# Kernel tuning notes

Hardware: AMD Instinct MI355X
Metric: run time of the kernel (lower is better)

Reference implementation:

```python
"""Hybrid decoder trunk: 2 layers of a parallel-branch hybrid block.

Per layer (pre-RMSNorm, plain residual adds):
  x += 1/2 * SwiGLU_a(RMSNorm(x))                         (macaron half-step FFN, before mixing)
  h  = RMSNorm(x); P = h @ W_in                           (ONE combined input projection)
  P -> [ret q | ret k | ret v | ret gate | swa q | swa k | swa v | mem q | branch-gate logits]
  branch A: chunkwise retention, 4 heads, per-head decay gamma_h = 1 - 2^(-5-h), xPos-style rotation
  branch B: sliding-window (128) GQA, 16 q heads / 2 kv heads, learned per-head sinks, NoPE, banded blocks
  branch C: cross-attention into 256 memory tokens, 4 heads, NoPE
  y = sum_b sigmoid(gate_b(h)) * (branch_b @ W_up_b);  x += y @ W_o   (ONE output projection)
  x += 1/2 * SwiGLU_b(RMSNorm(x))                         (macaron half-step FFN, after mixing)
Final RMSNorm.
Inputs: x (BATCH, SEQ, D_MODEL) f32, mem (BATCH, MEM_LEN, D_MODEL) f32, per-layer weights stacked on a leading DEPTH axis.
Output: (BATCH, SEQ, D_MODEL).
"""
import jax, jax.numpy as jnp
from jax import lax

D_MODEL = 1024
BATCH = 8
SEQ = 4096
DEPTH = 2

MEM_LEN = 256
EPS = 1e-6
ROPE_BASE = 10000.0
RET_HEADS = 4
RET_DK = 128
RET_DV = 256
RET_CHUNK = 128
SWA_Q_HEADS = 16
SWA_KV_HEADS = 2
SWA_HD = 64
SWA_WINDOW = 128
MEM_HEADS = 4
MEM_HD = 256
D_FF = 2816
N_BRANCH = 3

RET_QK_W = RET_HEADS * RET_DK
RET_V_W = RET_HEADS * RET_DV
SWA_Q_W = SWA_Q_HEADS * SWA_HD
SWA_KV_W = SWA_KV_HEADS * SWA_HD
MEM_Q_W = MEM_HEADS * MEM_HD
SPLITS = [RET_QK_W, RET_QK_W, RET_V_W, RET_V_W, SWA_Q_W, SWA_KV_W, SWA_KV_W, MEM_Q_W, N_BRANCH * D_MODEL]
IN_W = sum(SPLITS)
SPLIT_POINTS = [sum(SPLITS[:i + 1]) for i in range(len(SPLITS) - 1)]
NEG_INF = -1e30


def rmsnorm(x, g):
    xf = x.astype(jnp.float32)
    y = xf * lax.rsqrt(jnp.mean(xf * xf, axis=-1, keepdims=True) + EPS)
    return (y * g.astype(jnp.float32)).astype(x.dtype)


def swiglu(h, w1, w3, w2):
    return (jax.nn.silu(h @ w1) * (h @ w3)) @ w2


def rotary(x):
    S, d = x.shape[1], x.shape[-1]
    half = d // 2
    inv = ROPE_BASE ** (-jnp.arange(half, dtype=jnp.float32) / half)
    ang = jnp.arange(S, dtype=jnp.float32)[:, None] * inv[None, :]
    cos = jnp.cos(ang)[None, :, None, :]
    sin = jnp.sin(ang)[None, :, None, :]
    x1, x2 = x[..., :half], x[..., half:]
    return jnp.concatenate([x1 * cos - x2 * sin, x1 * sin + x2 * cos], axis=-1)


def retention(q, k, v):
    """Chunkwise-recurrent retention. q,k: (B,S,H,dk), v: (B,S,H,dv) -> (B,S,H,dv)."""
    out_dtype = v.dtype
    B, S, H, dk = q.shape
    dv = v.shape[-1]
    C = RET_CHUNK
    N = S // C
    f32 = jnp.float32
    log_g = jnp.log1p(-jnp.power(2.0, -5.0 - jnp.arange(H, dtype=f32)))
    q = rotary(q.astype(f32))
    k = rotary(k.astype(f32)) * (dk ** -0.5)
    v = v.astype(f32)
    qc = q.reshape(B, N, C, H, dk)
    kc = k.reshape(B, N, C, H, dk)
    vc = v.reshape(B, N, C, H, dv)
    i = jnp.arange(C, dtype=f32)
    diff = i[:, None] - i[None, :]
    intra_decay = jnp.where(diff[None] >= 0,
                            jnp.exp(jnp.maximum(diff, 0.0)[None] * log_g[:, None, None]), 0.0)
    s = jnp.einsum('bnchd,bnshd->bnhcs', qc, kc) * intra_decay
    intra = jnp.einsum('bnhcs,bnshe->bnche', s, vc)
    zeta = jnp.exp((C - 1 - i)[:, None] * log_g[None, :])
    xi = jnp.exp((i + 1)[:, None] * log_g[None, :])
    chunk_state = jnp.einsum('bnchd,bnche->bnhde', kc * zeta[..., None], vc)
    g_chunk = jnp.exp(C * log_g)[:, None, None]

    def step(R, st):
        return R * g_chunk + st, R

    _, prev = lax.scan(step, jnp.zeros((B, H, dk, dv), f32), jnp.moveaxis(chunk_state, 1, 0))
    prev = jnp.moveaxis(prev, 0, 1)
    cross = jnp.einsum('bnchd,bnhde->bnche', qc * xi[..., None], prev)
    return (intra + cross).reshape(B, S, H, dv).astype(out_dtype)


def sliding_window_attention(q, k, v, sinks):
    """Causal sliding-window GQA with per-head sinks in banded blocks.
    q: (B,S,Hq,hd), k,v: (B,S,Hkv,hd), sinks: (Hq,) -> (B,S,Hq*hd)."""
    B, S, Hq, hd = q.shape
    Hkv = k.shape[2]
    G = Hq // Hkv
    W = SWA_WINDOW
    N = S // W
    qb = q.reshape(B, N, W, Hkv, G, hd)
    kb = k.reshape(B, N, W, Hkv, hd)
    vb = v.reshape(B, N, W, Hkv, hd)
    pad = ((0, 0), (1, 0), (0, 0), (0, 0), (0, 0))
    kk = jnp.concatenate([jnp.pad(kb, pad)[:, :-1], kb], axis=2)
    vv = jnp.concatenate([jnp.pad(vb, pad)[:, :-1], vb], axis=2)
    s = jnp.einsum('bnqkgd,bnskd->bnkgqs', qb, kk,
                   preferred_element_type=jnp.float32) * (hd ** -0.5)
    qpos = jnp.arange(W)[:, None] + W
    kpos = jnp.arange(2 * W)[None, :]
    rel = qpos - kpos
    band = (rel >= 0) & (rel < W)
    first = (jnp.arange(N) == 0)[:, None, None] & (kpos < W)[None]
    valid = band[None] & ~first
    s = jnp.where(valid[None, :, None, None], s, NEG_INF)
    sink = sinks.astype(jnp.float32).reshape(Hkv, G)[None, None, :, :, None, None]
    m = jnp.maximum(jnp.max(s, axis=-1, keepdims=True), sink)
    p = jnp.exp(s - m)
    p = p / (jnp.sum(p, axis=-1, keepdims=True) + jnp.exp(sink - m))
    o = jnp.einsum('bnkgqs,bnskd->bnqkgd', p.astype(v.dtype), vv)
    return o.reshape(B, S, Hq * hd)


def memory_attention(q, mk, mv):
    """q: (B,S,H,d), mk,mv: (B,M,H,d) -> (B,S,H*d)."""
    B, S, H, d = q.shape
    s = jnp.einsum('bshd,bmhd->bhsm', q, mk, preferred_element_type=jnp.float32) * (d ** -0.5)
    p = jax.nn.softmax(s, axis=-1)
    o = jnp.einsum('bhsm,bmhd->bshd', p.astype(mv.dtype), mv)
    return o.reshape(B, S, H * d)


def setup_inputs(seed: int = 0) -> dict:
    key = jax.random.key(seed)
    ks = jax.random.split(key, 24)
    L, D, F = DEPTH, D_MODEL, D_FF

    def w(k, shape, fan_in):
        return jax.random.normal(k, shape, jnp.float32) * (fan_in ** -0.5)

    def gain(k, shape):
        return 1.0 + 0.02 * jax.random.normal(k, shape, jnp.float32)

    return {
        "x": jax.random.normal(ks[0], (BATCH, SEQ, D), jnp.float32),
        "mem": jax.random.normal(ks[1], (BATCH, MEM_LEN, D), jnp.float32),
        "norm_ffn1": gain(ks[2], (L, D)),
        "ffn1_w1": w(ks[3], (L, D, F), D),
        "ffn1_w3": w(ks[4], (L, D, F), D),
        "ffn1_w2": w(ks[5], (L, F, D), F),
        "norm_mix": gain(ks[6], (L, D)),
        "w_in": w(ks[7], (L, D, IN_W), D),
        "ret_gn": gain(ks[8], (L, RET_V_W)),
        "swa_sinks": 0.5 * jax.random.normal(ks[9], (L, SWA_Q_HEADS), jnp.float32),
        "norm_mem": gain(ks[10], (L, D)),
        "w_mem_kv": w(ks[11], (L, D, 2 * MEM_Q_W), D),
        "w_up_ret": w(ks[12], (L, RET_V_W, D), RET_V_W),
        "w_up_swa": w(ks[13], (L, SWA_Q_W, D), SWA_Q_W),
        "w_up_mem": w(ks[14], (L, MEM_Q_W, D), MEM_Q_W),
        "w_o": w(ks[15], (L, D, D), D),
        "norm_ffn2": gain(ks[16], (L, D)),
        "ffn2_w1": w(ks[17], (L, D, F), D),
        "ffn2_w3": w(ks[18], (L, D, F), D),
        "ffn2_w2": w(ks[19], (L, F, D), F),
        "norm_final": gain(ks[20], (D,)),
    }


def reference(x, mem, norm_ffn1, ffn1_w1, ffn1_w3, ffn1_w2, norm_mix, w_in, ret_gn, swa_sinks,
              norm_mem, w_mem_kv, w_up_ret, w_up_swa, w_up_mem, w_o, norm_ffn2, ffn2_w1,
              ffn2_w3, ffn2_w2, norm_final):
    B, S, D = x.shape
    for l in range(DEPTH):
        h = rmsnorm(x, norm_ffn1[l])
        x = x + 0.5 * swiglu(h, ffn1_w1[l], ffn1_w3[l], ffn1_w2[l])

        h = rmsnorm(x, norm_mix[l])
        proj = h @ w_in[l]
        rq, rk, rv, rg, sq, sk, sv, mq, gl = jnp.split(proj, SPLIT_POINTS, axis=-1)

        ret = retention(rq.reshape(B, S, RET_HEADS, RET_DK),
                        rk.reshape(B, S, RET_HEADS, RET_DK),
                        rv.reshape(B, S, RET_HEADS, RET_DV))
        ret = rmsnorm(ret, ret_gn[l].reshape(RET_HEADS, RET_DV))
        ret = ret.reshape(B, S, RET_V_W) * jax.nn.silu(rg)

        swa = sliding_window_attention(sq.reshape(B, S, SWA_Q_HEADS, SWA_HD),
                                       sk.reshape(B, S, SWA_KV_HEADS, SWA_HD),
                                       sv.reshape(B, S, SWA_KV_HEADS, SWA_HD),
                                       swa_sinks[l])

        mkv = rmsnorm(mem, norm_mem[l]) @ w_mem_kv[l]
        mk, mv = jnp.split(mkv, 2, axis=-1)
        mo = memory_attention(mq.reshape(B, S, MEM_HEADS, MEM_HD),
                              mk.reshape(B, MEM_LEN, MEM_HEADS, MEM_HD),
                              mv.reshape(B, MEM_LEN, MEM_HEADS, MEM_HD))

        gates = jax.nn.sigmoid(gl.reshape(B, S, N_BRANCH, D))
        merged = (gates[:, :, 0] * (ret @ w_up_ret[l])
                  + gates[:, :, 1] * (swa @ w_up_swa[l])
                  + gates[:, :, 2] * (mo @ w_up_mem[l]))
        x = x + merged @ w_o[l]

        h = rmsnorm(x, norm_ffn2[l])
        x = x + 0.5 * swiglu(h, ffn2_w1[l], ffn2_w3[l], ffn2_w2[l])
    return rmsnorm(x, norm_final)
```

## Files before the change

kernel.hip:

```cpp
#include <hip/hip_runtime.h>
#include <hip/hip_cooperative_groups.h>
#include <cstdio>
#include <cstdint>
namespace cg = cooperative_groups;

#ifndef MK_ONE_LAUNCH
#define MK_ONE_LAUNCH 1
#endif

#ifndef DBL_MASK
#define DBL_MASK 0
#endif
#ifndef PHMASK
#define PHMASK 0xffff
#endif
#define LAS __attribute__((address_space(3)))
typedef unsigned short bf16_t;
typedef short bf16x8 __attribute__((ext_vector_type(8)));
typedef short bf16x4 __attribute__((ext_vector_type(4)));
typedef float f32x4 __attribute__((ext_vector_type(4)));
typedef float f32x2 __attribute__((ext_vector_type(2)));
typedef unsigned u32x4 __attribute__((ext_vector_type(4)));
typedef unsigned u32x2 __attribute__((ext_vector_type(2)));

// ... 73 lines not shown
            for (int m = 0; m < 4; ++m) { bf16_t* rowp = O + (size_t)(row0 + ai * HALF + m * 16) * ldc + col0;
                const float rs = rsqrtf(((q4[ai][m].x + q4[ai][m].y) + (q4[ai][m].z + q4[ai][m].w)) * (1.f / 1024.f) + 1e-6f);
#pragma unroll
                for (int bj = 0; bj < 2; ++bj) { const f32x4 v0 = acc[ai][bj][m][0] * rs, v1 = acc[ai][bj][m][1] * rs;
                    u32x4 w; w.x = cvt_pk_bf16(v0[0], v0[1]); w.y = cvt_pk_bf16(v0[2], v0[3]); w.z = cvt_pk_bf16(v1[0], v1[1]); w.w = cvt_pk_bf16(v1[2], v1[3]);
                    *(u32x4*)(rowp + bj * HALF) = w; } }
    }
};
struct EpiSwiglu {
    static constexpr bool PERM = true;
    bf16_t* U; int ldu; const float* ssq;
    __device__ __forceinline__ void operator()(const f32x4 (&acc)[2][2][4][2], const Unit& u, int wr, int wc, int fr, int fq) const {
        const int row0 = u.pm * BM + wr * 64 + fr, col0 = u.pn * 128 + wc * 16 + 4 * fq;
        f32x4 q4[2][4];
#pragma unroll
        for (int ai = 0; ai < 2; ++ai)
#pragma unroll
            for (int m = 0; m < 4; ++m) q4[ai][m] = *(const f32x4*)(ssq + (size_t)(row0 + ai * HALF + m * 16) * 4);
#pragma unroll
        for (int ai = 0; ai < 2; ++ai)
#pragma unroll
            for (int m = 0; m < 4; ++m) { bf16_t* rowp = U + (size_t)(row0 + ai * HALF + m * 16) * ldu + col0;
                const float rs = rsqrtf(((q4[ai][m].x + q4[ai][m].y) + (q4[ai][m].z + q4[ai][m].w)) * (1.f / 1024.f) + 1e-6f);
#pragma unroll
                for (int bj = 0; bj < 2; ++bj) { const f32x4 a = acc[ai][bj][m][0] * rs, b = acc[ai][bj][m][1] * rs;
                    float r[4];
#pragma unroll
                    for (int j = 0; j < 4; ++j) r[j] = a[j] * sigmoidf_(a[j]) * b[j];
                    u32x2 w; w.x = cvt_pk_bf16(r[0], r[1]); w.y = cvt_pk_bf16(r[2], r[3]);
                    *(u32x2*)(rowp + bj * 64) = w; } }
    }
};
struct EpiResid {
    static constexpr bool PERM = false;
    const float* src; float* dst; bf16_t* xb; float* ssq; int ld; float scale; LAS float* red;
    __device__ __forceinline__ void operator()(const f32x4 (&acc)[2][2][4][2], const Unit& u, int wr, int wc, int fr, int fq) const {
        const int row0 = u.pm * BM + wr * 64 + fr, col0 = u.pn * BM + wc * 32 + 4 * fq;
#pragma unroll
        for (int ai = 0; ai < 2; ++ai)
#pragma unroll
            for (int m = 0; m < 4; ++m) { const int row = row0 + ai * HALF + m * 16; const size_t ro = (size_t)row * ld + col0; float ss = 0.f;
#pragma unroll
                for (int bj = 0; bj < 2; ++bj)
#pragma unroll
                    for (int n = 0; n < 2; ++n) { const f32x4 v = *(const f32x4*)(src + ro + bj * HALF + n * 16) + acc[ai][bj][m][n] * scale;
                        *(f32x4*)(dst + ro + bj * HALF + n * 16) = v;
                        *(u32x2*)(xb + ro + bj * HALF + n * 16) = (u32x2){cvt_pk_bf16(v[0], v[1]), cvt_pk_bf16(v[2], v[3])};
                        ss += (v[0] * v[0] + v[1] * v[1]) + (v[2] * v[2] + v[3] * v[3]); }
                ss += __shfl_xor(ss, 16); ss += __shfl_xor(ss, 32);
                if (fq == 0) red[(ai * HALF + wr * 64 + m * 16 + fr) * 4 + wc] = ss; }
        asm volatile("s_waitcnt lgkmcnt(0)" ::: "memory"); __builtin_amdgcn_s_barrier(); asm volatile("" ::: "memory");
        const int t = (wr * 4 + wc) * 64 + fq * 16 + fr;
        if (t < 256) { const f32x4 q = *(const LAS f32x4*)(red + t * 4); ssq[(size_t)(u.pm * BM + t) * 4 + u.pn] = (q.x + q.y) + (q.z + q.w); }
    }
};
struct EpiGate {
    static constexpr bool PERM = true;
    bf16_t* Mg; const bf16_t* gl; int ldg;
    __device__ __forceinline__ void operator()(const f32x4 (&acc)[2][2][4][2], const Unit& u, int wr, int wc, int fr, int fq) const {
        const int row0 = u.pm * BM + wr * 64 + fr, col0 = u.pn * BM + wc * 32 + 8 * fq;
#pragma unroll
        for (int ai = 0; ai < 2; ++ai)
#pragma unroll
            for (int m = 0; m < 4; ++m) { const int row = row0 + ai * HALF + m * 16;
                bf16_t* mp = Mg + (size_t)row * 1024 + col0; const bf16_t* gp = gl + (size_t)row * ldg + u.z * 1024 + col0;
#pragma unroll
                for (int bj = 0; bj < 2; ++bj) { const f32x4 v0 = acc[ai][bj][m][0], v1 = acc[ai][bj][m][1];
                    const u32x4 g = *(const u32x4*)(gp + bj * HALF);
                    u32x4 o = (u32x4){0u, 0u, 0u, 0u};
                    if (u.z > 0) o = *(const u32x4*)(mp + bj * HALF);
                    float r[8];
                    r[0] = bflo(o.x) + sigmoidf_(bflo(g.x)) * v0[0]; r[1] = bfhi(o.x) + sigmoidf_(bfhi(g.x)) * v0[1];
                    r[2] = bflo(o.y) + sigmoidf_(bflo(g.y)) * v0[2]; r[3] = bfhi(o.y) + sigmoidf_(bfhi(g.y)) * v0[3];
                    r[4] = bflo(o.z) + sigmoidf_(bflo(g.z)) * v1[0]; r[5] = bfhi(o.z) + sigmoidf_(bfhi(g.z)) * v1[1];
                    r[6] = bflo(o.w) + sigmoidf_(bflo(g.w)) * v1[2]; r[7] = bfhi(o.w) + sigmoidf_(bfhi(g.w)) * v1[3];
                    u32x4 w; w.x = cvt_pk_bf16(r[0], r[1]); w.y = cvt_pk_bf16(r[2], r[3]); w.z = cvt_pk_bf16(r[4], r[5]); w.w = cvt_pk_bf16(r[6], r[7]);
                    *(u32x4*)(mp + bj * HALF) = w; } }
    }
};
struct EpiMkv {
    static constexpr bool PERM = true;
// ... 90 lines not shown
                for (int m = 0; m < 4; ++m)
#pragma unroll
                    for (int n = 0; n < 2; ++n) acc[a][b][m][n] = (f32x4){0.f, 0.f, 0.f, 0.f};
        cur = nxt; cA = nA; cB = nB; ++ui;
        if (wr == 1) PG8_BAR;
    }
    PG8_WAIT_V(0);
    PG8_BAR;
#undef PG8_SA
#undef PG8_SB
#undef PG8_STAGE
#undef PG8_LDA
#undef PG8_LDB
#undef PG8_MMA
#undef PG8_WAIT_V
#undef PG8_WAIT_L
#undef PG8_BAR
#undef PG8_SCHED
#undef PG8_ABASE
#undef PG8_BBASE
}
}

__device__ __forceinline__ void rms_row_bf16(const float* xrow, const float* g, bf16_t* orow, int lane) {
    const f32x4* xr = (const f32x4*)xrow + lane; const f32x4* gr = (const f32x4*)g + lane;
    f32x4 v[4]; float s = 0.f;
#pragma unroll
    for (int j = 0; j < 4; ++j) { v[j] = xr[64 * j]; s += (v[j].x * v[j].x + v[j].y * v[j].y) + (v[j].z * v[j].z + v[j].w * v[j].w); }
    const float rstd = rsqrtf(wave_sum(s) * (1.f / 1024.f) + 1e-6f);
    u32x2* o8 = (u32x2*)orow + lane;
#pragma unroll
    for (int j = 0; j < 4; ++j) { const f32x4 gg = gr[64 * j]; u32x2 w; w.x = cvt_pk_bf16(v[j].x * rstd * gg.x, v[j].y * rstd * gg.y); w.y = cvt_pk_bf16(v[j].z * rstd * gg.z, v[j].w * rstd * gg.w); o8[64 * j] = w; }
}
__device__ __forceinline__ void rms_row_f32(const float* xrow, const float* g, float* orow, int lane) {
    const f32x4* xr = (const f32x4*)xrow + lane; const f32x4* gr = (const f32x4*)g + lane;
    f32x4 v[4]; float s = 0.f;
#pragma unroll
    for (int j = 0; j < 4; ++j) { v[j] = xr[64 * j]; s += (v[j].x * v[j].x + v[j].y * v[j].y) + (v[j].z * v[j].z + v[j].w * v[j].w); }
    const float rstd = rsqrtf(wave_sum(s) * (1.f / 1024.f) + 1e-6f);
    f32x4* o = (f32x4*)orow + lane;
#pragma unroll
    for (int j = 0; j < 4; ++j) { const f32x4 gg = gr[64 * j]; o[64 * j] = v[j] * rstd * gg; }
}

__device__ __forceinline__ void wt_item(const float* W, int K, int N, bf16_t* WT, int mode, int item, LAS float* scr, int lane, const float* gain) {
    const int nblk = N >> 5, kb = item / nblk, nb = item - kb * nblk, k0 = kb * 64, n0 = nb * 32;
#pragma unroll 16
    for (int i = 0; i < 32; ++i) { const int kk = 2 * i + (lane >> 5); scr[kk * 33 + (lane & 31)] = W[(size_t)(k0 + kk) * N + n0 + (lane & 31)]; }
    asm volatile("s_waitcnt lgkmcnt(0)" ::: "memory");
    const int c = lane & 7;
    f32x4 ga = (f32x4){1.f, 1.f, 1.f, 1.f}, gb = ga;
    if (gain) { ga = *(const f32x4*)(gain + k0 + 8 * c); gb = *(const f32x4*)(gain + k0 + 8 * c + 4); }
#pragma unroll
    for (int j = 0; j < 4; ++j) { const int n = (lane >> 3) + 8 * j, sn = n0 + n; const LAS float* q = scr + (8 * c) * 33 + n;
        const int dr = mode == 0 ? sn : (8 * (sn >> 2) + (sn & 3) + (mode == 2 ? 4 : 0));
        u32x4 o; o.x = cvt_pk_bf16(q[0 * 33] * ga.x, q[1 * 33] * ga.y); o.y = cvt_pk_bf16(q[2 * 33] * ga.z, q[3 * 33] * ga.w); o.z = cvt_pk_bf16(q[4 * 33] * gb.x, q[5 * 33] * gb.y); o.w = cvt_pk_bf16(q[6 * 33] * gb.z, q[7 * 33] * gb.w);
        *(u32x4*)(WT + (size_t)dr * K + k0 + 8 * c) = o; }
    asm volatile("s_waitcnt lgkmcnt(0)" ::: "memory");
}

__device__ __forceinline__ void rot16(const bf16_t* row, const f32x2* tabrow, int jg, float sc, unsigned (&y1)[8], unsigned (&y2)[8]) {
    const u32x4 a0 = *(const u32x4*)(row + jg * 16), a1 = *(const u32x4*)(row + jg * 16 + 8);
    const u32x4 b0 = *(const u32x4*)(row + 64 + jg * 16), b1 = *(const u32x4*)(row + 64 + jg * 16 + 8);
    const unsigned aw[8] = {a0.x, a0.y, a0.z, a0.w, a1.x, a1.y, a1.z, a1.w};
    const unsigned bw[8] = {b0.x, b0.y, b0.z, b0.w, b1.x, b1.y, b1.z, b1.w};
    const f32x4* tp = (const f32x4*)(tabrow + jg * 16);
#pragma unroll
    for (int i = 0; i < 8; ++i) {
        const f32x4 cs = tp[i];
        const float x1a = bflo(aw[i]), x1b = bfhi(aw[i]), x2a = bflo(bw[i]), x2b = bfhi(bw[i]);
        y1[i] = cvt_pk_bf16((x1a * cs.x - x2a * cs.y) * sc, (x1b * cs.z - x2b * cs.w) * sc);
        y2[i] = cvt_pk_bf16((x1a * cs.y + x2a * cs.x) * sc, (x1b * cs.w + x2b * cs.z) * sc);
    }
}

constexpr int RP = 136;

__device__ __forceinline__ void ret_state_item(const bf16_t* proj, const f32x2* tab, float* states, int item, LAS unsigned char* lds, int tid) {
    const int wave = tid >> 6, lane = tid & 63, fr = lane & 15, fq = lane >> 4;
    const int h = item & 3, n = (item >> 2) & 31, bl = item >> 7;
    const size_t tok0 = (size_t)bl * SEQ + n * 128;
    LAS bf16_t* KT = (LAS bf16_t*)lds;
    LAS bf16_t* VT = (LAS bf16_t*)(lds + 128 * RP * 2);
    const float lg = log2g(h);
    {
        const int c = tid >> 2, jg = tid & 3;
        const bf16_t* row = proj + (tok0 + c) * INW + C_RK + h * 128;
        unsigned y1[8], y2[8];
        rot16(row, tab + (size_t)(n * 128 + c) * 64, jg, 0.08838834764831845f * exp2f(-(float)(c + 1) * lg), y1, y2);
#pragma unroll
        for (int i = 0; i < 8; ++i) {
            const int j = jg * 16 + 2 * i;
            KT[(j) * RP + c] = (bf16_t)(y1[i] & 0xffffu); KT[(j + 1) * RP + c] = (bf16_t)(y1[i] >> 16);
            KT[(j + 64) * RP + c] = (bf16_t)(y2[i] & 0xffffu); KT[(j + 65) * RP + c] = (bf16_t)(y2[i] >> 16);
        }
        const bf16_t* vrow = proj + (tok0 + c) * INW + C_RV + h * 256 + jg * 64;
#pragma unroll
        for (int i = 0; i < 8; ++i) {
            const u32x4 v = *(const u32x4*)(vrow + i * 8);
            const unsigned vw[4] = {v.x, v.y, v.z, v.w};
#pragma unroll
            for (int k = 0; k < 4; ++k) { const int e = jg * 64 + i * 8 + 2 * k; VT[e * RP + c] = (bf16_t)(vw[k] & 0xffffu); VT[(e + 1) * RP + c] = (bf16_t)(vw[k] >> 16); }
        }
    }
    __syncthreads();
    f32x4 acc[8][2];
#pragma unroll
    for (int dt = 0; dt < 8; ++dt) { acc[dt][0] = (f32x4){0.f, 0.f, 0.f, 0.f}; acc[dt][1] = (f32x4){0.f, 0.f, 0.f, 0.f}; }
#pragma unroll
    for (int ks = 0; ks < 4; ++ks) {
        bf16x8 bfr[2];
#pragma unroll
        for (int et = 0; et < 2; ++et) bfr[et] = *(const LAS bf16x8*)(VT + (32 * wave + 16 * et + fr) * RP + 32 * ks + 8 * fq);
#pragma unroll
        for (int dt = 0; dt < 8; ++dt) {
            const bf16x8 a = *(const LAS bf16x8*)(KT + (16 * dt + fr) * RP + 32 * ks + 8 * fq);
            acc[dt][0] = mfma16(a, bfr[0], acc[dt][0]); acc[dt][1] = mfma16(a, bfr[1], acc[dt][1]);
        }
    }
    const float gch = exp2f(128.f * lg);
    float* sp = states + (size_t)item * 32768;
#pragma unroll
    for (int et = 0; et < 2; ++et)
#pragma unroll
        for (int dt = 0; dt < 8; ++dt) *(f32x4*)(sp + (size_t)(32 * wave + 16 * et + fr) * 128 + 16 * dt + 4 * fq) = acc[dt][et] * gch;
    __syncthreads();
}

__device__ __forceinline__ void ret_scan(float* states, int gtid, int nthreads, int dry) {
    for (int i = gtid; i < 16 * 8192; i += nthreads) {
        const int bh = i >> 13, off = i & 8191, bl = bh >> 2, h = bh & 3;
        const float g = exp2f(128.f * log2g(h));
        f32x4* p = (f32x4*)(states + ((size_t)(bl * 32) * 4 + h) * 32768) + off;
        f32x4 R = (f32x4){0.f, 0.f, 0.f, 0.f};
        for (int n0 = 0; n0 < 32; n0 += 8) {
            f32x4 s[8];
#pragma unroll
            for (int k = 0; k < 8; ++k) s[k] = p[(size_t)(n0 + k) * 32768];
#pragma unroll
            for (int k = 0; k < 8; ++k) { if (!dry) p[(size_t)(n0 + k) * 32768] = R; R = R * g + s[k]; }
        }
    }
}

__device__ __forceinline__ void ret_out_item(bf16_t* proj, const f32x2* tab, const float* states, const float* gn, int item, LAS unsigned char* lds, int tid, int dry) {
    const int wave = tid >> 6, lane = tid & 63, fr = lane & 15, fq = lane >> 4;
    const int h = item & 3, n = (item >> 2) & 31, bl = item >> 7;
    const size_t tok0 = (size_t)bl * SEQ + n * 128;
    LAS bf16_t* QS = (LAS bf16_t*)lds;
    LAS bf16_t* KS = (LAS bf16_t*)(lds + 128 * RP * 2);
    LAS bf16_t* VT = (LAS bf16_t*)(lds + 2 * 128 * RP * 2);
    LAS float* red = (LAS float*)(lds + 4 * 128 * RP * 2);
    const float lg = log2g(h);
    {
        const int c = tid >> 2, jg = tid & 3;
        const f32x2* tr = tab + (size_t)(n * 128 + c) * 64;
        unsigned y1[8], y2[8];
        rot16(proj + (tok0 + c) * INW + C_RQ + h * 128, tr, jg, exp2f((float)(c + 1) * lg), y1, y2);
        *(LAS u32x4*)(QS + c * RP + jg * 16) = (u32x4){y1[0], y1[1], y1[2], y1[3]}; *(LAS u32x4*)(QS + c * RP + jg * 16 + 8) = (u32x4){y1[4], y1[5], y1[6], y1[7]};
        *(LAS u32x4*)(QS + c * RP + 64 + jg * 16) = (u32x4){y2[0], y2[1], y2[2], y2[3]}; *(LAS u32x4*)(QS + c * RP + 64 + jg * 16 + 8) = (u32x4){y2[4], y2[5], y2[6], y2[7]};
        rot16(proj + (tok0 + c) * INW + C_RK + h * 128, tr, jg, 0.08838834764831845f * exp2f(-(float)(c + 1) * lg), y1, y2);
        *(LAS u32x4*)(KS + c * RP + jg * 16) = (u32x4){y1[0], y1[1], y1[2], y1[3]}; *(LAS u32x4*)(KS + c * RP + jg * 16 + 8) = (u32x4){y1[4], y1[5], y1[6], y1[7]};
        *(LAS u32x4*)(KS + c * RP + 64 + jg * 16) = (u32x4){y2[0], y2[1], y2[2], y2[3]}; *(LAS u32x4*)(KS + c * RP + 64 + jg * 16 + 8) = (u32x4){y2[4], y2[5], y2[6], y2[7]};
        const bf16_t* vrow = proj + (tok0 + c) * INW + C_RV + h * 256 + jg * 64;
#pragma unroll
        for (int i = 0; i < 8; ++i) {
            const u32x4 v = *(const u32x4*)(vrow + i * 8);
            const unsigned vw[4] = {v.x, v.y, v.z, v.w};
#pragma unroll
            for (int k = 0; k < 4; ++k) { const int e = jg * 64 + i * 8 + 2 * k; VT[e * RP + c] = (bf16_t)(vw[k] & 0xffffu); VT[(e + 1) * RP + c] = (bf16_t)(vw[k] >> 16); }
        }
    }
    __syncthreads();
    unsigned pk[8][2];
    {
        f32x4 pacc[8];
#pragma unroll
        for (int st = 0; st < 8; ++st) pacc[st] = (f32x4){0.f, 0.f, 0.f, 0.f};
#pragma unroll
        for (int ks = 0; ks < 4; ++ks) {
            const bf16x8 b = *(const LAS bf16x8*)(QS + (16 * wave + fr) * RP + 32 * ks + 8 * fq);
#pragma unroll
            for (int st = 0; st < 8; ++st) { const bf16x8 a = *(const LAS bf16x8*)(KS + (16 * st + fr) * RP + 32 * ks + 8 * fq); pacc[st] = mfma16(a, b, pacc[st]); }
        }
        const int c = 16 * wave + fr;
#pragma unroll
        for (int st = 0; st < 8; ++st) { float v[4];
#pragma unroll
            for (int j = 0; j < 4; ++j) { const int s = 16 * st + 4 * fq + j; v[j] = (s <= c) ? pacc[st][j] : 0.f; }
            pk[st][0] = cvt_pk_bf16(v[0], v[1]); pk[st][1] = cvt_pk_bf16(v[2], v[3]); }
    }
    __syncthreads();
    {
        const int c = 16 * wave + fr;
#pragma unroll
        for (int st = 0; st < 8; ++st) *(LAS u32x2*)(KS + c * RP + 16 * st + 4 * fq) = (u32x2){pk[st][0], pk[st][1]};
    }
    __syncthreads();
    f32x4 acc[2][8];
#pragma unroll
    for (int et = 0; et < 2; ++et)
#pragma unroll
        for (int ct = 0; ct < 8; ++ct) acc[et][ct] = (f32x4){0.f, 0.f, 0.f, 0.f};
    const float* sp = states + (size_t)item * 32768;
#pragma unroll
    for (int ks = 0; ks < 4; ++ks) {
        bf16x8 av[2], ar[2];
#pragma unroll
        for (int et = 0; et < 2; ++et) {
            const int e = 32 * wave + 16 * et + fr;
            av[et] = *(const LAS bf16x8*)(VT + e * RP + 32 * ks + 8 * fq);
            const f32x4 r0 = *(const f32x4*)(sp + (size_t)e * 128 + 32 * ks + 8 * fq), r1 = *(const f32x4*)(sp + (size_t)e * 128 + 32 * ks + 8 * fq + 4);
            u32x4 w; w.x = cvt_pk_bf16(r0.x, r0.y); w.y = cvt_pk_bf16(r0.z, r0.w); w.z = cvt_pk_bf16(r1.x, r1.y); w.w = cvt_pk_bf16(r1.z, r1.w);
            ar[et] = __builtin_bit_cast(bf16x8, w);
        }
#pragma unroll
        for (int ct = 0; ct < 8; ++ct) {
            const bf16x8 bp = *(const LAS bf16x8*)(KS + (16 * ct + fr) * RP + 32 * ks + 8 * fq);
            const bf16x8 bq = *(const LAS bf16x8*)(QS + (16 * ct + fr) * RP + 32 * ks + 8 * fq);
#pragma unroll
            for (int et = 0; et < 2; ++et) { acc[et][ct] = mfma16(av[et], bp, acc[et][ct]); acc[et][ct] = mfma16(ar[et], bq, acc[et][ct]); }
        }
    }
#pragma unroll
    for (int ct = 0; ct < 8; ++ct) {
        float s = 0.f;
#pragma unroll
        for (int et = 0; et < 2; ++et) s += (acc[et][ct][0] * acc[et][ct][0] + acc[et][ct][1] * acc[et][ct][1]) + (acc[et][ct][2] * acc[et][ct][2] + acc[et][ct][3] * acc[et][ct][3]);
        s += __shfl_xor(s, 16); s += __shfl_xor(s, 32);
        if (fq == 0) red[wave * 128 + 16 * ct + fr] = s;
    }
    __syncthreads();
#pragma unroll
    for (int ct = 0; ct < 8; ++ct) {
        const int c = 16 * ct + fr;
        float s = 0.f;
#pragma unroll
        for (int w = 0; w < 8; ++w) s += red[w * 128 + c];
        const float rstd = rsqrtf(s * (1.f / 256.f) + 1e-6f);
        bf16_t* grow = proj + (tok0 + c) * INW + C_RG + h * 256;
#pragma unroll
        for (int et = 0; et < 2; ++et) {
            const int e = 32 * wave + 16 * et + 4 * fq;
            const u32x2 gw = *(const u32x2*)(grow + e);
            const f32x4 gg = *(const f32x4*)(gn + h * 256 + e);
            const float g0 = bflo(gw.x), g1 = bfhi(gw.x), g2 = bflo(gw.y), g3 = bfhi(gw.y);
            const float o0 = acc[et][ct][0] * rstd * gg.x * g0 * sigmoidf_(g0), o1 = acc[et][ct][1] * rstd * gg.y * g1 * sigmoidf_(g1);
// ... 170 lines not shown
    __syncthreads();
    if (threadIdx.x == 0) {
        unsigned* bar = b.bar;
        __builtin_amdgcn_s_waitcnt(0);
        unsigned nloc = b.st[0], nx = b.st[1];
        if (nloc == 0u) { xcd_barrier_complete(bar, b.x, nloc, nx); b.st[0] = nloc; b.st[1] = nx; }
        const unsigned old = xb_add(&bar[XB_XSUB(b.x)], 1u);
        const unsigned gen = old / nloc;
        if (old + 1u == (gen + 1u) * nloc) {
            __builtin_amdgcn_fence(__ATOMIC_RELEASE, "agent");
            asm volatile("s_waitcnt vmcnt(0)" ::: "memory");
            const unsigned og = xb_add(&bar[XB_TOP], 1u);
            const unsigned tg = og / nx;
            if (og + 1u == (tg + 1u) * nx) xb_add(&bar[XB_TOPGEN], 1u);
            else XB_SPIN(xb_ld(&bar[XB_TOPGEN]) == tg, bar);
            __builtin_amdgcn_fence(__ATOMIC_ACQUIRE, "agent");
            xb_add(&bar[XB_XGEN(b.x)], 1u);
            asm volatile("s_waitcnt vmcnt(0)" ::: "memory");
        } else {
            XB_SPIN(xb_ld(&bar[XB_XGEN(b.x)]) == gen, bar);
            __builtin_amdgcn_fence(__ATOMIC_ACQUIRE, "agent");
            asm volatile("s_waitcnt vmcnt(0)" ::: "memory");
        }
    }
    __syncthreads();
}

__device__ __forceinline__ void run_phase(const Params& p, int ph, LAS unsigned char* lds, int dry) {
    int tid = threadIdx.x; asm volatile("" : "+v"(tid));
    const int lane = tid & 63, wave = tid >> 6;
    int G = gridDim.x, cu = blockIdx.x; asm volatile("" : "+s"(G), "+s"(cu));
    const int gw = cu * 8 + wave, ngw = G * 8;
    unsigned char* ws = p.ws; asm volatile("" : "+s"(ws));
    float* X = p.out; asm volatile("" : "+s"(X));
    const float* xin = p.in[0]; asm volatile("" : "+s"(xin));
    bf16_t* Hb = (bf16_t*)(ws + WS_H);
    if ((PHMASK & 1) && ph == NPH - 1) {
        for (int r = gw; r < T_ALL; r += ngw) rms_row_f32(X + (size_t)r * DM, p.in[20], X + (size_t)r * DM, lane);
        return;
    }
    const int l = ph / NPL, k = ph - l * NPL;
    float* ssq1 = (float*)(ws + WS_SSQ); float* ssq2 = ssq1 + 4 * T_ALL; float* ssq3 = ssq2 + 4 * T_ALL;
    if (k == 0) {
        const size_t oFF = (size_t)l * DM * FF, oDD = (size_t)l * DM * DM;
        constexpr int I_F = 16 * 88, I_IN = 16 * 264, I_MKV = 16 * 64, I_DD = 16 * 32;
        constexpr int NIT = 6 * I_F + I_IN + I_MKV + 4 * I_DD;
        LAS float* scr = (LAS float*)(lds + wave * 8704);
        const float* g1 = p.in[2] + l * DM; const float* gm = p.in[6] + l * DM; const float* g2 = p.in[16] + l * DM; const float* gnone = nullptr;
        for (int it = gw; it < NIT; it += ngw) {
            int r = it;
            if (r < I_F) { wt_item(p.in[3] + oFF, DM, FF, (bf16_t*)(ws + WS_W13A), 1, r, scr, lane, g1); continue; } r -= I_F;
            if (r < I_F) { wt_item(p.in[4] + oFF, DM, FF, (bf16_t*)(ws + WS_W13A), 2, r, scr, lane, g1); continue; } r -= I_F;
            if (r < I_F) { wt_item(p.in[5] + oFF, FF, DM, (bf16_t*)(ws + WS_W2A), 0, r, scr, lane, gnone); continue; } r -= I_F;
            if (r < I_F) { wt_item(p.in[17] + oFF, DM, FF, (bf16_t*)(ws + WS_W13B), 1, r, scr, lane, g2); continue; } r -= I_F;
            if (r < I_F) { wt_item(p.in[18] + oFF, DM, FF, (bf16_t*)(ws + WS_W13B), 2, r, scr, lane, g2); continue; } r -= I_F;
            if (r < I_F) { wt_item(p.in[19] + oFF, FF, DM, (bf16_t*)(ws + WS_W2B), 0, r, scr, lane, gnone); continue; } r -= I_F;
            if (r < I_IN) { wt_item(p.in[7] + (size_t)l * DM * INW, DM, INW, (bf16_t*)(ws + WS_WIN), 0, r, scr, lane, gm); continue; } r -= I_IN;
            if (r < I_MKV) { wt_item(p.in[11] + (size_t)l * DM * 2048, DM, 2048, (bf16_t*)(ws + WS_WMKV), 0, r, scr, lane, gnone); continue; } r -= I_MKV;
            if (r < I_DD) { wt_item(p.in[12] + oDD, DM, DM, (bf16_t*)(ws + WS_WUP), 0, r, scr, lane, gnone); continue; } r -= I_DD;
            if (r < I_DD) { wt_item(p.in[13] + oDD, DM, DM, (bf16_t*)(ws + WS_WUP) + (size_t)DM * DM, 0, r, scr, lane, gnone); continue; } r -= I_DD;
            if (r < I_DD) { wt_item(p.in[14] + oDD, DM, DM, (bf16_t*)(ws + WS_WUP) + (size_t)2 * DM * DM, 0, r, scr, lane, gnone); continue; } r -= I_DD;
            wt_item(p.in[15] + oDD, DM, DM, (bf16_t*)(ws + WS_WO), 0, r, scr, lane, gnone);
        }
        for (int r = gw; r < 2048; r += ngw) rms_row_bf16(p.in[1] + (size_t)r * DM, p.in[10] + l * DM, (bf16_t*)(ws + WS_MEMH) + (size_t)r * DM, lane);
        if (l == 0) {
            for (int r = gw; r < T_ALL; r += ngw) {
                const f32x4* xr = (const f32x4*)(xin + (size_t)r * DM) + lane; u32x2* o8 = (u32x2*)(Hb + (size_t)r * DM) + lane; float sacc = 0.f;
#pragma unroll
                for (int j = 0; j < 4; ++j) { const f32x4 v = xr[64 * j]; sacc += (v.x * v.x + v.y * v.y) + (v.z * v.z + v.w * v.w); o8[64 * j] = (u32x2){cvt_pk_bf16(v.x, v.y), cvt_pk_bf16(v.z, v.w)}; }
                sacc = wave_sum(sacc); if (lane == 0) *(f32x4*)(ssq1 + (size_t)r * 4) = (f32x4){sacc, 0.f, 0.f, 0.f};
            }
            f32x2* tab = (f32x2*)(ws + WS_TAB);
            for (int i = cu * 512 + tid; i < SEQ * 64; i += G * 512) {
                const int pos = i >> 6, j = i & 63;
                const float inv = exp2f(-(float)j * (13.287712379549449f / 64.f));
                const float ang = (float)pos * inv;
                double rr = (double)ang * 0.15915494309189535; rr -= rint(rr);
                const float rf = (float)rr;
                tab[i] = (f32x2){__builtin_amdgcn_cosf(rf), __builtin_amdgcn_sinf(rf)};
            }
        }
        return;
    }
    if (k == 1 || k == 14) {
        pg8::Gemm g; g.A = (k == 1) ? Hb : (const bf16_t*)(ws + WS_XB3); g.Bt = (const bf16_t*)(ws + (k == 1 ? WS_W13A : WS_W13B)); g.M = T_ALL; g.N = 2 * FF; g.K = DM; g.lda = DM; g.zoff0 = g.zoff1 = g.zoff2 = 0; g.zB = 0;
        pg8::Order S; S.init(g.M, g.N, G, cu, 1);
        pg8::EpiSwiglu E; E.U = (bf16_t*)(ws + WS_U); E.ldu = FF; E.ssq = (k == 1) ? ssq1 : ssq3;
        pg8::gemm_phase(lds, g, S, E, tid);
        return;
    }
    if (k == 2 || k == 15 || k == 13) {
        pg8::Gemm g; pg8::EpiResid E; E.red = (LAS float*)(lds + pg8::STAGE_BYTES); g.zoff0 = g.zoff1 = g.zoff2 = 0; g.zB = 0; g.N = DM; g.M = T_ALL; E.ld = DM; E.dst = X;
        if (k == 2 || k == 15) {
            g.A = (const bf16_t*)(ws + WS_U); g.Bt = (const bf16_t*)(ws + (k == 2 ? WS_W2A : WS_W2B)); g.K = FF; g.lda = FF;
            E.src = (l == 0 && k == 2) ? xin : (const float*)X; E.scale = 0.5f; E.xb = Hb; E.ssq = (k == 2) ? ssq2 : ssq1;
        } else {
            g.A = Hb; g.Bt = (const bf16_t*)(ws + WS_WO); g.K = DM; g.lda = DM;
            E.src = X; E.scale = 1.0f; E.xb = (bf16_t*)(ws + WS_XB3); E.ssq = ssq3;
        }
        pg8::Order S; S.init(g.M, g.N, G, cu, 1);
        pg8::gemm_phase(lds, g, S, E, tid);
        return;
    }
    const int half = (k - 3) / 5, s = (k - 3) - 5 * half;
    bf16_t* proj = (bf16_t*)(ws + WS_PROJ);
    float* states = (float*)(ws + WS_ST);
    const f32x2* tab = (const f32x2*)(ws + WS_TAB);
    if (s == 0) {
        pg8::Gemm g; g.A = Hb + (size_t)half * T_HALF * DM; g.Bt = (const bf16_t*)(ws + WS_WIN); g.M = T_HALF; g.N = INW; g.K = DM; g.lda = DM; g.zoff0 = g.zoff1 = g.zoff2 = 0; g.zB = 0;
        pg8::Order S; S.init(g.M, g.N, G, cu, 1);
        pg8::EpiStore E; E.O = proj; E.ldc = INW; E.ssq = ssq2 + (size_t)half * T_HALF * 4;
        pg8::gemm_phase(lds, g, S, E, tid);
        if (half == 0) {
            pg8::Gemm g2; g2.A = (const bf16_t*)(ws + WS_MEMH); g2.Bt = (const bf16_t*)(ws + WS_WMKV); g2.M = 2048; g2.N = 2048; g2.K = DM; g2.lda = DM; g2.zoff0 = g2.zoff1 = g2.zoff2 = 0; g2.zB = 0;
            pg8::Order S2; S2.init(2048, 2048, G, (cu >= 64 && cu < 128) ? cu - 64 : G, 1);
            pg8::EpiMkv E2; E2.mk = (bf16_t*)(ws + WS_MK); E2.mvT = (bf16_t*)(ws + WS_MVT);
            pg8::gemm_phase(lds, g2, S2, E2, tid);
        }
        return;
    }
    if (s == 1) {
        for (int it = cu; it < 512; it += G) ret_state_item(proj, tab, states, it, lds, tid);
        for (int it = cu; it < 256; it += G) swa_item(proj, p.in[9] + l * 16, it, lds, tid, dry);
        for (int it = cu; it < 512; it += G) mem_item(proj, (const bf16_t*)(ws + WS_MK), (const bf16_t*)(ws + WS_MVT), half * 4, it, lds, tid, dry);
        return;
    }
    if (s == 2) { ret_scan(states, cu * 512 + tid, G * 512, dry); return; }
    if (s == 3) {
        for (int it = cu; it < 512; it += G) ret_out_item(proj, tab, states, p.in[8] + l * 1024, it, lds, tid, dry);
        return;
    }
    {
        pg8::Gemm g; g.A = proj; g.Bt = (const bf16_t*)(ws + WS_WUP); g.M = T_HALF; g.N = DM; g.K = DM; g.lda = INW; g.zoff0 = C_RG; g.zoff1 = C_SQ; g.zoff2 = C_MQ; g.zB = (long)DM * DM;
        pg8::Order S; S.init(g.M, g.N, G, cu, 3);
        pg8::EpiGate E; E.Mg = Hb + (size_t)half * T_HALF * DM; E.gl = proj + C_GL; E.ldg = INW;
        pg8::gemm_phase(lds, g, S, E, tid);
    }
}

__global__ __launch_bounds__(512, 2) void mega(Params p, int ph_lo, int ph_hi) {
    extern __shared__ __attribute__((aligned(16))) unsigned char shm[];
    LAS unsigned char* lds = (LAS unsigned char*)shm;
    cg::grid_group grid = cg::this_grid();
    volatile LAS unsigned* st = (volatile LAS unsigned*)(lds + LDS_PHASE);
    if (threadIdx.x == 0) { st[0] = 0u; st[1] = 0u; st[2] = 0u; st[3] = 0u; }
    __syncthreads();
    const XcdBarrier xb = xcd_barrier_post((unsigned*)(p.ws + WS_BAR), st);
    for (int ph = ph_lo; ph < ph_hi; ++ph) {
        run_phase(p, ph, lds, 0);
        if (ph + 1 < ph_hi) { if (ph_hi < 0) grid.sync(); else xcd_barrier(xb); }
    }
}

extern "C" void kernel_launch(void* const* d_in, const int* in_sizes, int n_in, void* d_out, int out_size, void* d_ws, size_t ws_size, hipStream_t stream) {
    static int grid = 0;
    if (grid == 0) {
        if (n_in != 21 || out_size != T_ALL * DM || ws_size < WS_END) { fprintf(stderr, "kernel_launch: unexpected shapes (n_in %d out %d ws %zu need %zu)\n", n_in, out_size, ws_size, (size_t)WS_END); grid = -1; return; }
        int dev = 0, cus = 0, per_cu = 0;
        if (hipGetDevice(&dev) != hipSuccess || hipDeviceGetAttribute(&cus, hipDeviceAttributeMultiprocessorCount, dev) != hipSuccess) { grid = -1; return; }
        if (hipFuncSetAttribute((const void*)mega, hipFuncAttributeMaxDynamicSharedMemorySize, LDS_BYTES) != hipSuccess) { fprintf(stderr, "kernel_launch: hipFuncSetAttribute failed\n"); grid = -1; return; }
        if (hipOccupancyMaxActiveBlocksPerMultiprocessor(&per_cu, (const void*)mega, 512, LDS_BYTES) != hipSuccess || per_cu < 1) { fprintf(stderr, "kernel_launch: occupancy query says %d\n", per_cu); per_cu = 1; }
        (void)hipGetLastError();
        grid = cus;
    }
    if (grid <= 0) return;
    Params p{};
    for (int i = 0; i < 21; ++i) p.in[i] = (const float*)d_in[i];
    p.out = (float*)d_out; p.ws = (unsigned char*)d_ws;
    (void)hipMemsetAsync((unsigned char*)d_ws + WS_BAR, 0, 16384, stream);
#if MK_ONE_LAUNCH
    int lo = 0, hi = NPH;
    void* args[] = {&p, &lo, &hi};
    hipError_t e = hipLaunchCooperativeKernel((const void*)mega, dim3(grid), dim3(512), args, LDS_BYTES, stream);
    if (e != hipSuccess) fprintf(stderr, "cooperative launch failed: %s (grid %d)\n", hipGetErrorString(e), grid);
#else
    for (int ph = 0; ph < NPH; ++ph) hipLaunchKernelGGL(mega, dim3(grid), dim3(512), LDS_BYTES, stream, p, ph, ph + 1);
#endif
}
```

Before: 5.611 ms.

## Keep residual stream and retention chunk states in bf16

The residual stream now lives as bf16 in the output buffer and is updated in place by the residual epilogues. This removes the separate f32 residual reads and writes plus the extra bf16 copy. The retention chunk states are also stored and scanned in bf16, which halves their traffic and removes a conversion when they are loaded. A final RMSNorm reads the bf16 residual and writes f32 output. A disabled-by-default phase-repeat timing hook (DBL_MASK, dry runs) is added as well. The cost is extra rounding error that accumulates across the residual adds and in the state scan.

```diff
diff --git a/kernel.hip b/kernel.hip
--- a/kernel.hip
+++ b/kernel.hip
@@ -129,21 +129,27 @@
     }
 };
 struct EpiResid {
-    static constexpr bool PERM = false;
-    const float* src; float* dst; bf16_t* xb; float* ssq; int ld; float scale; LAS float* red;
+    static constexpr bool PERM = true;
+    const bf16_t* src; bf16_t* dst; float* ssq; int ld; float scale; LAS float* red;
     __device__ __forceinline__ void operator()(const f32x4 (&acc)[2][2][4][2], const Unit& u, int wr, int wc, int fr, int fq) const {
-        const int row0 = u.pm * BM + wr * 64 + fr, col0 = u.pn * BM + wc * 32 + 4 * fq;
+        const int row0 = u.pm * BM + wr * 64 + fr, col0 = u.pn * BM + wc * 32 + 8 * fq;
+        u32x4 sv[2][4][2];
 #pragma unroll
         for (int ai = 0; ai < 2; ++ai)
 #pragma unroll
-            for (int m = 0; m < 4; ++m) { const int row = row0 + ai * HALF + m * 16; const size_t ro = (size_t)row * ld + col0; float ss = 0.f;
-#pragma unroll
-                for (int bj = 0; bj < 2; ++bj)
-#pragma unroll
-                    for (int n = 0; n < 2; ++n) { const f32x4 v = *(const f32x4*)(src + ro + bj * HALF + n * 16) + acc[ai][bj][m][n] * scale;
-                        *(f32x4*)(dst + ro + bj * HALF + n * 16) = v;
-                        *(u32x2*)(xb + ro + bj * HALF + n * 16) = (u32x2){cvt_pk_bf16(v[0], v[1]), cvt_pk_bf16(v[2], v[3])};
-                        ss += (v[0] * v[0] + v[1] * v[1]) + (v[2] * v[2] + v[3] * v[3]); }
+            for (int m = 0; m < 4; ++m)
+#pragma unroll
+                for (int bj = 0; bj < 2; ++bj) sv[ai][m][bj] = *(const u32x4*)(src + (size_t)(row0 + ai * HALF + m * 16) * ld + col0 + bj * HALF);
+#pragma unroll
+        for (int ai = 0; ai < 2; ++ai)
+#pragma unroll
+            for (int m = 0; m < 4; ++m) { const size_t ro = (size_t)(row0 + ai * HALF + m * 16) * ld + col0; float ss = 0.f;
+#pragma unroll
+                for (int bj = 0; bj < 2; ++bj) { const u32x4 w = sv[ai][m][bj]; const f32x4 a0 = acc[ai][bj][m][0], a1 = acc[ai][bj][m][1];
+                    const float v0 = bflo(w.x) + a0[0] * scale, v1 = bfhi(w.x) + a0[1] * scale, v2 = bflo(w.y) + a0[2] * scale, v3 = bfhi(w.y) + a0[3] * scale;
+                    const float v4 = bflo(w.z) + a1[0] * scale, v5 = bfhi(w.z) + a1[1] * scale, v6 = bflo(w.w) + a1[2] * scale, v7 = bfhi(w.w) + a1[3] * scale;
+                    *(u32x4*)(dst + ro + bj * HALF) = (u32x4){cvt_pk_bf16(v0, v1), cvt_pk_bf16(v2, v3), cvt_pk_bf16(v4, v5), cvt_pk_bf16(v6, v7)};
+                    ss += ((v0 * v0 + v1 * v1) + (v2 * v2 + v3 * v3)) + ((v4 * v4 + v5 * v5) + (v6 * v6 + v7 * v7)); }
                 ss += __shfl_xor(ss, 16); ss += __shfl_xor(ss, 32);
                 if (fq == 0) red[(ai * HALF + wr * 64 + m * 16 + fr) * 4 + wc] = ss; }
         asm volatile("s_waitcnt lgkmcnt(0)" ::: "memory"); __builtin_amdgcn_s_barrier(); asm volatile("" ::: "memory");
@@ -300,15 +306,18 @@
 #pragma unroll
     for (int j = 0; j < 4; ++j) { const f32x4 gg = gr[64 * j]; u32x2 w; w.x = cvt_pk_bf16(v[j].x * rstd * gg.x, v[j].y * rstd * gg.y); w.y = cvt_pk_bf16(v[j].z * rstd * gg.z, v[j].w * rstd * gg.w); o8[64 * j] = w; }
 }
-__device__ __forceinline__ void rms_row_f32(const float* xrow, const float* g, float* orow, int lane) {
-    const f32x4* xr = (const f32x4*)xrow + lane; const f32x4* gr = (const f32x4*)g + lane;
-    f32x4 v[4]; float s = 0.f;
-#pragma unroll
-    for (int j = 0; j < 4; ++j) { v[j] = xr[64 * j]; s += (v[j].x * v[j].x + v[j].y * v[j].y) + (v[j].z * v[j].z + v[j].w * v[j].w); }
+__device__ __forceinline__ void rms_row_final(const bf16_t* xrow, const float* g, float* orow, int lane) {
+    const u32x4 a = *((const u32x4*)xrow + lane), b = *((const u32x4*)xrow + 64 + lane);
+    float v[16] = {bflo(a.x), bfhi(a.x), bflo(a.y), bfhi(a.y), bflo(a.z), bfhi(a.z), bflo(a.w), bfhi(a.w), bflo(b.x), bfhi(b.x), bflo(b.y), bfhi(b.y), bflo(b.z), bfhi(b.z), bflo(b.w), bfhi(b.w)};
+    float s = 0.f;
+#pragma unroll
+    for (int j = 0; j < 16; ++j) s += v[j] * v[j];
     const float rstd = rsqrtf(wave_sum(s) * (1.f / 1024.f) + 1e-6f);
-    f32x4* o = (f32x4*)orow + lane;
-#pragma unroll
-    for (int j = 0; j < 4; ++j) { const f32x4 gg = gr[64 * j]; o[64 * j] = v[j] * rstd * gg; }
+#pragma unroll
+    for (int hh = 0; hh < 2; ++hh)
+#pragma unroll
+        for (int q = 0; q < 2; ++q) { const int e = hh * 512 + lane * 8 + q * 4; const f32x4 gg = *(const f32x4*)(g + e);
+            *(f32x4*)(orow + e) = (f32x4){v[hh * 8 + q * 4 + 0] * rstd * gg.x, v[hh * 8 + q * 4 + 1] * rstd * gg.y, v[hh * 8 + q * 4 + 2] * rstd * gg.z, v[hh * 8 + q * 4 + 3] * rstd * gg.w}; }
 }
 
 __device__ __forceinline__ void wt_item(const float* W, int K, int N, bf16_t* WT, int mode, int item, LAS float* scr, int lane, const float* gain) {
@@ -344,7 +353,7 @@
 
 constexpr int RP = 136;
 
-__device__ __forceinline__ void ret_state_item(const bf16_t* proj, const f32x2* tab, float* states, int item, LAS unsigned char* lds, int tid) {
+__device__ __forceinline__ void ret_state_item(const bf16_t* proj, const f32x2* tab, bf16_t* states, int item, LAS unsigned char* lds, int tid) {
     const int wave = tid >> 6, lane = tid & 63, fr = lane & 15, fq = lane >> 4;
     const int h = item & 3, n = (item >> 2) & 31, bl = item >> 7;
     const size_t tok0 = (size_t)bl * SEQ + n * 128;
@@ -387,31 +396,32 @@
         }
     }
     const float gch = exp2f(128.f * lg);
-    float* sp = states + (size_t)item * 32768;
+    bf16_t* sp = states + (size_t)item * 32768;
 #pragma unroll
     for (int et = 0; et < 2; ++et)
 #pragma unroll
-        for (int dt = 0; dt < 8; ++dt) *(f32x4*)(sp + (size_t)(32 * wave + 16 * et + fr) * 128 + 16 * dt + 4 * fq) = acc[dt][et] * gch;
-    __syncthreads();
-}
-
-__device__ __forceinline__ void ret_scan(float* states, int gtid, int nthreads, int dry) {
+        for (int dt = 0; dt < 8; ++dt) { const f32x4 v = acc[dt][et] * gch; *(u32x2*)(sp + (size_t)(32 * wave + 16 * et + fr) * 128 + 16 * dt + 4 * fq) = (u32x2){cvt_pk_bf16(v[0], v[1]), cvt_pk_bf16(v[2], v[3])}; }
+    __syncthreads();
+}
+
+__device__ __forceinline__ void ret_scan(bf16_t* states, int gtid, int nthreads, int dry) {
     for (int i = gtid; i < 16 * 8192; i += nthreads) {
         const int bh = i >> 13, off = i & 8191, bl = bh >> 2, h = bh & 3;
         const float g = exp2f(128.f * log2g(h));
-        f32x4* p = (f32x4*)(states + ((size_t)(bl * 32) * 4 + h) * 32768) + off;
+        u32x2* p = (u32x2*)(states + ((size_t)(bl * 32) * 4 + h) * 32768) + off;
         f32x4 R = (f32x4){0.f, 0.f, 0.f, 0.f};
         for (int n0 = 0; n0 < 32; n0 += 8) {
-            f32x4 s[8];
-#pragma unroll
-            for (int k = 0; k < 8; ++k) s[k] = p[(size_t)(n0 + k) * 32768];
-#pragma unroll
-            for (int k = 0; k < 8; ++k) { if (!dry) p[(size_t)(n0 + k) * 32768] = R; R = R * g + s[k]; }
-        }
-    }
-}
-
-__device__ __forceinline__ void ret_out_item(bf16_t* proj, const f32x2* tab, const float* states, const float* gn, int item, LAS unsigned char* lds, int tid, int dry) {
+            u32x2 sv[8];
+#pragma unroll
+            for (int k = 0; k < 8; ++k) sv[k] = p[(size_t)(n0 + k) * 32768];
+#pragma unroll
+            for (int k = 0; k < 8; ++k) { if (!dry) p[(size_t)(n0 + k) * 32768] = (u32x2){cvt_pk_bf16(R[0], R[1]), cvt_pk_bf16(R[2], R[3])};
+                R = R * g + (f32x4){bflo(sv[k].x), bfhi(sv[k].x), bflo(sv[k].y), bfhi(sv[k].y)}; }
+        }
+    }
+}
+
+__device__ __forceinline__ void ret_out_item(bf16_t* proj, const f32x2* tab, const bf16_t* states, const float* gn, int item, LAS unsigned char* lds, int tid, int dry) {
     const int wave = tid >> 6, lane = tid & 63, fr = lane & 15, fq = lane >> 4;
     const int h = item & 3, n = (item >> 2) & 31, bl = item >> 7;
     const size_t tok0 = (size_t)bl * SEQ + n * 128;
@@ -470,7 +480,7 @@
     for (int et = 0; et < 2; ++et)
 #pragma unroll
         for (int ct = 0; ct < 8; ++ct) acc[et][ct] = (f32x4){0.f, 0.f, 0.f, 0.f};
-    const float* sp = states + (size_t)item * 32768;
+    const bf16_t* sp = states + (size_t)item * 32768;
 #pragma unroll
     for (int ks = 0; ks < 4; ++ks) {
         bf16x8 av[2], ar[2];
@@ -478,9 +488,7 @@
         for (int et = 0; et < 2; ++et) {
             const int e = 32 * wave + 16 * et + fr;
             av[et] = *(const LAS bf16x8*)(VT + e * RP + 32 * ks + 8 * fq);
-            const f32x4 r0 = *(const f32x4*)(sp + (size_t)e * 128 + 32 * ks + 8 * fq), r1 = *(const f32x4*)(sp + (size_t)e * 128 + 32 * ks + 8 * fq + 4);
-            u32x4 w; w.x = cvt_pk_bf16(r0.x, r0.y); w.y = cvt_pk_bf16(r0.z, r0.w); w.z = cvt_pk_bf16(r1.x, r1.y); w.w = cvt_pk_bf16(r1.z, r1.w);
-            ar[et] = __builtin_bit_cast(bf16x8, w);
+            ar[et] = *(const bf16x8*)(sp + (size_t)e * 128 + 32 * ks + 8 * fq);
         }
 #pragma unroll
         for (int ct = 0; ct < 8; ++ct) {
@@ -717,11 +725,11 @@
     int G = gridDim.x, cu = blockIdx.x; asm volatile("" : "+s"(G), "+s"(cu));
     const int gw = cu * 8 + wave, ngw = G * 8;
     unsigned char* ws = p.ws; asm volatile("" : "+s"(ws));
-    float* X = p.out; asm volatile("" : "+s"(X));
+    bf16_t* XB = (bf16_t*)p.out; asm volatile("" : "+s"(XB));
     const float* xin = p.in[0]; asm volatile("" : "+s"(xin));
     bf16_t* Hb = (bf16_t*)(ws + WS_H);
     if ((PHMASK & 1) && ph == NPH - 1) {
-        for (int r = gw; r < T_ALL; r += ngw) rms_row_f32(X + (size_t)r * DM, p.in[20], X + (size_t)r * DM, lane);
+        for (int r = gw; r < T_ALL; r += ngw) rms_row_final(Hb + (size_t)r * DM, p.in[20], p.out + (size_t)r * DM, lane);
         return;
     }
     const int l = ph / NPL, k = ph - l * NPL;
@@ -750,7 +758,7 @@
         for (int r = gw; r < 2048; r += ngw) rms_row_bf16(p.in[1] + (size_t)r * DM, p.in[10] + l * DM, (bf16_t*)(ws + WS_MEMH) + (size_t)r * DM, lane);
         if (l == 0) {
             for (int r = gw; r < T_ALL; r += ngw) {
-                const f32x4* xr = (const f32x4*)(xin + (size_t)r * DM) + lane; u32x2* o8 = (u32x2*)(Hb + (size_t)r * DM) + lane; float sacc = 0.f;
+                const f32x4* xr = (const f32x4*)(xin + (size_t)r * DM) + lane; u32x2* o8 = (u32x2*)(XB + (size_t)r * DM) + lane; float sacc = 0.f;
 #pragma unroll
                 for (int j = 0; j < 4; ++j) { const f32x4 v = xr[64 * j]; sacc += (v.x * v.x + v.y * v.y) + (v.z * v.z + v.w * v.w); o8[64 * j] = (u32x2){cvt_pk_bf16(v.x, v.y), cvt_pk_bf16(v.z, v.w)}; }
                 sacc = wave_sum(sacc); if (lane == 0) *(f32x4*)(ssq1 + (size_t)r * 4) = (f32x4){sacc, 0.f, 0.f, 0.f};
@@ -768,20 +776,21 @@
         return;
     }
     if (k == 1 || k == 14) {
-        pg8::Gemm g; g.A = (k == 1) ? Hb : (const bf16_t*)(ws + WS_XB3); g.Bt = (const bf16_t*)(ws + (k == 1 ? WS_W13A : WS_W13B)); g.M = T_ALL; g.N = 2 * FF; g.K = DM; g.lda = DM; g.zoff0 = g.zoff1 = g.zoff2 = 0; g.zB = 0;
+        pg8::Gemm g; g.A = XB; g.Bt = (const bf16_t*)(ws + (k == 1 ? WS_W13A : WS_W13B)); g.M = T_ALL; g.N = 2 * FF; g.K = DM; g.lda = DM; g.zoff0 = g.zoff1 = g.zoff2 = 0; g.zB = 0;
         pg8::Order S; S.init(g.M, g.N, G, cu, 1);
         pg8::EpiSwiglu E; E.U = (bf16_t*)(ws + WS_U); E.ldu = FF; E.ssq = (k == 1) ? ssq1 : ssq3;
         pg8::gemm_phase(lds, g, S, E, tid);
         return;
     }
     if (k == 2 || k == 15 || k == 13) {
-        pg8::Gemm g; pg8::EpiResid E; E.red = (LAS float*)(lds + pg8::STAGE_BYTES); g.zoff0 = g.zoff1 = g.zoff2 = 0; g.zB = 0; g.N = DM; g.M = T_ALL; E.ld = DM; E.dst = X;
+        pg8::Gemm g; pg8::EpiResid E; E.red = (LAS float*)(lds + pg8::STAGE_BYTES); g.zoff0 = g.zoff1 = g.zoff2 = 0; g.zB = 0; g.N = DM; g.M = T_ALL; E.ld = DM; E.src = XB; E.dst = XB;
         if (k == 2 || k == 15) {
             g.A = (const bf16_t*)(ws + WS_U); g.Bt = (const bf16_t*)(ws + (k == 2 ? WS_W2A : WS_W2B)); g.K = FF; g.lda = FF;
-            E.src = (l == 0 && k == 2) ? xin : (const float*)X; E.scale = 0.5f; E.xb = Hb; E.ssq = (k == 2) ? ssq2 : ssq1;
+            E.scale = dry ? 0.f : 0.5f; E.ssq = (k == 2) ? ssq2 : ssq1;
+            if (k == 15 && l == 1) E.dst = Hb;
         } else {
             g.A = Hb; g.Bt = (const bf16_t*)(ws + WS_WO); g.K = DM; g.lda = DM;
-            E.src = X; E.scale = 1.0f; E.xb = (bf16_t*)(ws + WS_XB3); E.ssq = ssq3;
+            E.scale = dry ? 0.f : 1.0f; E.ssq = ssq3;
         }
         pg8::Order S; S.init(g.M, g.N, G, cu, 1);
         pg8::gemm_phase(lds, g, S, E, tid);
@@ -789,10 +798,10 @@
     }
     const int half = (k - 3) / 5, s = (k - 3) - 5 * half;
     bf16_t* proj = (bf16_t*)(ws + WS_PROJ);
-    float* states = (float*)(ws + WS_ST);
+    bf16_t* states = (bf16_t*)(ws + WS_ST);
     const f32x2* tab = (const f32x2*)(ws + WS_TAB);
     if (s == 0) {
-        pg8::Gemm g; g.A = Hb + (size_t)half * T_HALF * DM; g.Bt = (const bf16_t*)(ws + WS_WIN); g.M = T_HALF; g.N = INW; g.K = DM; g.lda = DM; g.zoff0 = g.zoff1 = g.zoff2 = 0; g.zB = 0;
+        pg8::Gemm g; g.A = XB + (size_t)half * T_HALF * DM; g.Bt = (const bf16_t*)(ws + WS_WIN); g.M = T_HALF; g.N = INW; g.K = DM; g.lda = DM; g.zoff0 = g.zoff1 = g.zoff2 = 0; g.zB = 0;
         pg8::Order S; S.init(g.M, g.N, G, cu, 1);
         pg8::EpiStore E; E.O = proj; E.ldc = INW; E.ssq = ssq2 + (size_t)half * T_HALF * 4;
         pg8::gemm_phase(lds, g, S, E, tid);
@@ -832,7 +841,11 @@
     __syncthreads();
     const XcdBarrier xb = xcd_barrier_post((unsigned*)(p.ws + WS_BAR), st);
     for (int ph = ph_lo; ph < ph_hi; ++ph) {
-        run_phase(p, ph, lds, 0);
+        int nrep = 1;
+#if DBL_MASK
+        { const int kk = (ph == NPH - 1) ? 16 : ph % NPL; nrep += (DBL_MASK >> kk) & 1; }
+#endif
+        for (int rep = 0; rep < nrep; ++rep) { int dry = rep; asm volatile("" : "+s"(dry)); run_phase(p, ph, lds, dry); if (rep + 1 < nrep) __syncthreads(); }
         if (ph + 1 < ph_hi) { if (ph_hi < 0) grid.sync(); else xcd_barrier(xb); }
     }
 }
```

Measured after the change: 5.293 ms. 5.7% less time.
